# Kernel optimization log

Measured on AMD Instinct MI355X. Metric: run time of the kernel, lower is better.

The kernel has to match this reference:

```python
"""Hybrid bidirectional encoder trunk: DEPTH post-norm DeepNorm layers.

Token-mixing sub-layer: one combined input projection whose output columns are
partitioned into three parallel head groups that all read the same input:
  * Hyena order-2 gated long convolution (512 channels, 8 groups x 64): centred
    width-3 short conv on (v, x1, x2), bidirectional implicit filters of length
    SEQ from a Sin-FFN over sinusoidal position features times an exponential
    decay window, applied by FFT with zero padding to 2L;
  * differential attention (4 heads, q/k halves of dim 64, values of dim 128,
    rotary theta=10000 on the full q/k head dim, learned lambda, per-head RMS
    sub-norm, swept over 128-query blocks);
  * memory cross-attention (4 heads of dim 128) into 256 memory tokens.
Group outputs are concatenated (1536) and mapped by one output projection:
  x <- LayerNorm(alpha * x + mix(x)).
Channel sub-layer: gated MLP with a centred width-3 depthwise conv between the
up-projection and the SiLU gate:  x <- LayerNorm(alpha * x + ffn(x)).

Inputs: x (BATCH, SEQ, D_MODEL), mem (BATCH, 256, D_MODEL), per-layer weights
stacked on a leading DEPTH axis.  Output: (BATCH, SEQ, D_MODEL).
"""
import math
import jax
import jax.numpy as jnp
from jax import lax

D_MODEL = 1024
BATCH = 16
SEQ = 2048
DEPTH = 1

MEM_TOKENS = 256
HYENA_WIDTH = 512
HYENA_ORDER = 2
FILTER_EMB = 33
FILTER_HIDDEN = 64
FILTER_OUT_SCALE = 0.1
HYENA_TARGET = 1e-2
HYENA_FAST_DECAY_PCT = 0.3
HYENA_SLOW_DECAY_PCT = 1.5
HYENA_MIN_DECAY = math.log(HYENA_TARGET) / HYENA_FAST_DECAY_PCT
HYENA_MAX_DECAY = math.log(HYENA_TARGET) / HYENA_SLOW_DECAY_PCT
DIFF_HEADS = 4
DIFF_HEAD_DIM = 64
DIFF_WIDTH = DIFF_HEADS * 2 * DIFF_HEAD_DIM
MEM_HEADS = 4
MEM_HEAD_DIM = 128
MEM_WIDTH = MEM_HEADS * MEM_HEAD_DIM
MIX_WIDTH = HYENA_WIDTH + DIFF_WIDTH + MEM_WIDTH
IN_WIDTH = 3 * HYENA_WIDTH + 3 * DIFF_WIDTH + MEM_WIDTH
D_FF = 2816
SHORT_CONV = 3
ROPE_THETA = 10000.0
Q_BLOCK = 128
LN_EPS = 1e-5
RMS_EPS = 1e-5
DEEPNORM_ALPHA = (2.0 * DEPTH) ** 0.25
DEEPNORM_BETA = (8.0 * DEPTH) ** -0.25


def layer_norm(x, g, b):
    xf = x.astype(jnp.float32)
    mu = jnp.mean(xf, axis=-1, keepdims=True)
    xc = xf - mu
    var = jnp.mean(xc * xc, axis=-1, keepdims=True)
    return (xc * lax.rsqrt(var + LN_EPS) * g.astype(jnp.float32) + b.astype(jnp.float32)).astype(x.dtype)


def dwconv3(x, w, b):
    xp = jnp.pad(x, ((0, 0), (1, 1), (0, 0)))
    return xp[:, :-2] * w[0] + xp[:, 1:-1] * w[1] + xp[:, 2:] * w[2] + b


def rope_tables(seq_len, dim):
    inv_freq = ROPE_THETA ** (-jnp.arange(0, dim, 2, dtype=jnp.float32) / dim)
    ang = jnp.arange(seq_len, dtype=jnp.float32)[:, None] * inv_freq[None, :]
    ang = jnp.concatenate([ang, ang], axis=-1)
    return jnp.cos(ang), jnp.sin(ang)


def apply_rope(t, cos, sin):
    half = t.shape[-1] // 2
    tf = t.astype(jnp.float32)
    rot = jnp.concatenate([-tf[..., half:], tf[..., :half]], axis=-1)
    return (tf * cos + rot * sin).astype(t.dtype)


def hyena_filter_spectrum(seq_len, w1, b1, freq, w2, b2, w3):
    '''rfft of the bidirectional implicit filters laid out on 2L points: (L+1, ORDER, C).'''
    f32 = jnp.float32
    t = jnp.linspace(0.0, 1.0, seq_len, dtype=f32)[:, None]
    bands = (FILTER_EMB - 1) // 2
    fr = jnp.linspace(1e-4, bands - 1, bands, dtype=f32)[None, :]
    w = 2.0 * math.pi * jnp.arange(seq_len, dtype=f32)[:, None] / seq_len
    z = jnp.concatenate([t, jnp.cos(fr * w), -jnp.sin(fr * w)], axis=-1)
    freq = freq.astype(f32)
    h = jnp.sin(freq * (z @ w1.astype(f32) + b1.astype(f32)))
    h = jnp.sin(freq * (h @ w2.astype(f32) + b2.astype(f32)))
    h = h @ w3.astype(f32)
    deltas = jnp.abs(jnp.linspace(HYENA_MIN_DECAY, HYENA_MAX_DECAY, HYENA_WIDTH, dtype=f32))
    decay = jnp.exp(-t * deltas[None, :])
    h = h.reshape(seq_len, HYENA_ORDER, 2, HYENA_WIDTH) * decay[:, None, None, :]
    h_fwd, h_bwd = h[:, :, 0], h[:, :, 1]
    k = jnp.concatenate([h_fwd, jnp.zeros_like(h_fwd[:1]), h_bwd[:0:-1]], axis=0)
    return jnp.fft.rfft(k, axis=0)


def fft_long_conv(z, k_f, bias):
    L = z.shape[1]
    z_f = jnp.fft.rfft(z, n=2 * L, axis=1)
    y = jnp.fft.irfft(z_f * k_f[None], n=2 * L, axis=1)[:, :L]
    return y + z * bias


def hyena_mixer(u, conv_w, conv_b, k_f, bias):
    u = dwconv3(u, conv_w, conv_b).astype(jnp.float32)
    v, x1, x2 = jnp.split(u, 3, axis=-1)
    bias = bias.astype(jnp.float32)
    z = x1 * fft_long_conv(v, k_f[:, 0], bias[0])
    z = x2 * fft_long_conv(z, k_f[:, 1], bias[1])
    return z


def diff_attention(q, k, v, lam_params, subln_g, lambda_init):
    B, S = q.shape[0], q.shape[1]
    d = DIFF_HEAD_DIM
    cos, sin = rope_tables(S, d)
    q = apply_rope(jnp.transpose(q, (0, 2, 3, 1, 4)), cos, sin)
    k = apply_rope(jnp.transpose(k, (0, 2, 3, 1, 4)), cos, sin)
    v = jnp.transpose(v, (0, 2, 1, 3))
    lp = lam_params.astype(jnp.float32)
    lam = jnp.exp(jnp.sum(lp[0] * lp[1])) - jnp.exp(jnp.sum(lp[2] * lp[3])) + lambda_init
    scale = d ** -0.5
    n_blk = S // Q_BLOCK
    q_blocks = jnp.moveaxis(q.reshape(B, DIFF_HEADS, 2, n_blk, Q_BLOCK, d), 3, 0)

    def attend(q_blk):
        s = jnp.einsum('bhcqd,bhckd->bhcqk', q_blk, k).astype(jnp.float32) * scale
        p = jax.nn.softmax(s, axis=-1)
        a = p[:, :, 0] - lam * p[:, :, 1]
        return jnp.einsum('bhqk,bhke->bhqe', a.astype(v.dtype), v)

    o = lax.map(attend, q_blocks)
    o = jnp.moveaxis(o, 0, 2).reshape(B, DIFF_HEADS, S, 2 * d)
    of = o.astype(jnp.float32)
    of = of * lax.rsqrt(jnp.mean(of * of, axis=-1, keepdims=True) + RMS_EPS)
    of = of * subln_g.astype(jnp.float32) * (1.0 - lambda_init)
    return jnp.transpose(of, (0, 2, 1, 3)).reshape(B, S, DIFF_WIDTH).astype(v.dtype)


def memory_attention(q, mem, w_kv):
    B, S = q.shape[0], q.shape[1]
    M = mem.shape[1]
    q = q.reshape(B, S, MEM_HEADS, MEM_HEAD_DIM)
    kv = mem @ w_kv
    k, v = jnp.split(kv, 2, axis=-1)
    k = k.reshape(B, M, MEM_HEADS, MEM_HEAD_DIM)
    v = v.reshape(B, M, MEM_HEADS, MEM_HEAD_DIM)
    s = jnp.einsum('bshd,bmhd->bhsm', q, k).astype(jnp.float32) * (MEM_HEAD_DIM ** -0.5)
    p = jax.nn.softmax(s, axis=-1)
    o = jnp.einsum('bhsm,bmhd->bshd', p.astype(v.dtype), v)
    return o.reshape(B, S, MEM_WIDTH)


def setup_inputs(seed: int = 0) -> dict:
    key = jax.random.key(seed)
    ks = jax.random.split(key, 24)
    f32 = jnp.float32

    def nrm(k, shape, scale):
        return jax.random.normal(k, shape, f32) * scale

    L = DEPTH
    return {
        'x': nrm(ks[0], (BATCH, SEQ, D_MODEL), 1.0),
        'mem': nrm(ks[1], (BATCH, MEM_TOKENS, D_MODEL), 1.0),
        'w_in': nrm(ks[2], (L, D_MODEL, IN_WIDTH), D_MODEL ** -0.5),
        'hy_conv_w': nrm(ks[3], (L, SHORT_CONV, 3 * HYENA_WIDTH), SHORT_CONV ** -0.5),
        'hy_conv_b': nrm(ks[4], (L, 3 * HYENA_WIDTH), 0.02),
        'hy_w1': nrm(ks[5], (L, FILTER_EMB, FILTER_HIDDEN), FILTER_EMB ** -0.5),
        'hy_b1': nrm(ks[6], (L, FILTER_HIDDEN), 0.1),
        'hy_freq': 1.0 + nrm(ks[7], (L, FILTER_HIDDEN), 0.1),
        'hy_w2': nrm(ks[8], (L, FILTER_HIDDEN, FILTER_HIDDEN), FILTER_HIDDEN ** -0.5),
        'hy_b2': nrm(ks[9], (L, FILTER_HIDDEN), 0.1),
        'hy_w3': nrm(ks[10], (L, FILTER_HIDDEN, 2 * HYENA_ORDER * HYENA_WIDTH), FILTER_OUT_SCALE * FILTER_HIDDEN ** -0.5),
        'hy_bias': nrm(ks[11], (L, HYENA_ORDER, HYENA_WIDTH), 0.5),
        'diff_lambda': nrm(ks[12], (L, 4, DIFF_HEAD_DIM), 0.1),
        'diff_subln_g': 1.0 + nrm(ks[13], (L, 2 * DIFF_HEAD_DIM), 0.02),
        'mem_w_kv': nrm(ks[14], (L, D_MODEL, 2 * MEM_WIDTH), D_MODEL ** -0.5),
        'w_out': nrm(ks[15], (L, MIX_WIDTH, D_MODEL), DEEPNORM_BETA * MIX_WIDTH ** -0.5),
        'ln1_g': 1.0 + nrm(ks[16], (L, D_MODEL), 0.02),
        'ln1_b': nrm(ks[17], (L, D_MODEL), 0.02),
        'ffn_w_up': nrm(ks[18], (L, D_MODEL, 2 * D_FF), D_MODEL ** -0.5),
        'ffn_conv_w': nrm(ks[19], (L, SHORT_CONV, 2 * D_FF), SHORT_CONV ** -0.5),
        'ffn_conv_b': nrm(ks[20], (L, 2 * D_FF), 0.02),
        'ffn_w_down': nrm(ks[21], (L, D_FF, D_MODEL), DEEPNORM_BETA * D_FF ** -0.5),
        'ln2_g': 1.0 + nrm(ks[22], (L, D_MODEL), 0.02),
        'ln2_b': nrm(ks[23], (L, D_MODEL), 0.02),
    }


def reference(x, mem, w_in, hy_conv_w, hy_conv_b, hy_w1, hy_b1, hy_freq, hy_w2, hy_b2, hy_w3,
              hy_bias, diff_lambda, diff_subln_g, mem_w_kv, w_out, ln1_g, ln1_b,
              ffn_w_up, ffn_conv_w, ffn_conv_b, ffn_w_down, ln2_g, ln2_b):
    B, S = x.shape[0], x.shape[1]
    s1 = 3 * HYENA_WIDTH
    s2 = s1 + DIFF_WIDTH
    s3 = s2 + DIFF_WIDTH
    s4 = s3 + DIFF_WIDTH
    for l in range(DEPTH):
        lambda_init = 0.8 - 0.6 * math.exp(-0.3 * l)
        proj = x @ w_in[l]
        hy_u, dq, dk, dv, mq = jnp.split(proj, [s1, s2, s3, s4], axis=-1)
        k_f = hyena_filter_spectrum(S, hy_w1[l], hy_b1[l], hy_freq[l], hy_w2[l], hy_b2[l], hy_w3[l])
        y_h = hyena_mixer(hy_u, hy_conv_w[l], hy_conv_b[l], k_f, hy_bias[l]).astype(x.dtype)
        y_d = diff_attention(dq.reshape(B, S, DIFF_HEADS, 2, DIFF_HEAD_DIM),
                             dk.reshape(B, S, DIFF_HEADS, 2, DIFF_HEAD_DIM),
                             dv.reshape(B, S, DIFF_HEADS, 2 * DIFF_HEAD_DIM),
                             diff_lambda[l], diff_subln_g[l], lambda_init)
        y_m = memory_attention(mq, mem, mem_w_kv[l])
        mix = jnp.concatenate([y_h, y_d, y_m], axis=-1) @ w_out[l]
        x = layer_norm(DEEPNORM_ALPHA * x + mix, ln1_g[l], ln1_b[l])
        h = dwconv3(x @ ffn_w_up[l], ffn_conv_w[l], ffn_conv_b[l])
        g, u = jnp.split(h, 2, axis=-1)
        y = (jax.nn.silu(g) * u) @ ffn_w_down[l]
        x = layer_norm(DEEPNORM_ALPHA * x + y, ln2_g[l], ln2_b[l])
    return x
```

## Files before the change

kernel.hip:

```cpp
#include <hip/hip_runtime.h>
#include <hip/hip_cooperative_groups.h>
#include <cstdio>
#include <cstdint>
namespace cg = cooperative_groups;
#define LAS __attribute__((address_space(3)))
namespace pg8 {
#define PG8_LAS __attribute__((address_space(3)))
typedef unsigned short bf16_t;
typedef short bf16x8 __attribute__((ext_vector_type(8)));
typedef float f32x4 __attribute__((ext_vector_type(4)));
typedef unsigned u32x4 __attribute__((ext_vector_type(4)));
constexpr int BM = 256, BK = 64, HALF = 128, HTB = HALF * BK * 2  , STAGE_BYTES = 8 * HTB, NXCD = 8, WGM = 8;

__host__ __device__ __forceinline__ int lds_byte(int r, int c) { const int st = (r >> 4) * 2 + (c >> 5), rr = r & 15, cc = c & 31, ob = rr * 64 + cc * 2; return st * 1024 + (ob ^ (((ob >> 9) & 1) << 5)); }
__host__ __device__ __forceinline__ void stage_rc(int b, int& R, int& C) { const int st = b / 1024, sb = b % 1024, swz = sb ^ (((sb >> 9) & 1) << 5); R = (st >> 1) * 16 + swz / 64; C = (st & 1) * 32 + (swz % 64) / 2; }
__host__ __device__ __forceinline__ int perm32(int rho) { const int n = rho >> 4, i = rho & 15; return 8 * (i >> 2) + 4 * n + (i & 3); }

struct Unit { int pm, pn; };
struct Gemm { const bf16_t* A; const bf16_t* Bt; int M, N, K; };

struct StaticOrder {
    int nM, nN, nwg, G, c;
    __host__ __device__ void init(int M, int N, int G_, int c_) { nM = M / BM; nN = N / BM; nwg = nM * nN; G = G_; c = c_; }
    __host__ __device__ bool next(int i, Unit& u) const {
        const long L = (long)i * G + c; if (L >= nwg) return false;
        int wgid = (int)L; { const int q = nwg / NXCD, r = nwg % NXCD, xcd = wgid % NXCD, off = wgid / NXCD; wgid = (xcd < r ? xcd * (q + 1) : r * (q + 1) + (xcd - r) * q) + off; }
        const int nig = WGM * nN, gid = wgid / nig, fm = gid * WGM, gsz = (nM - fm) < WGM ? (nM - fm) : WGM;
        u.pm = fm + ((wgid % nig) % gsz); u.pn = (wgid % nig) / gsz; return true;
    }
    __device__ __forceinline__ void a_ready(const Unit&) const {}
    __device__ __forceinline__ void done(const Unit&) const {}
    __device__ __forceinline__ long a_off(const Unit& u, size_t tstep) const { return (long)((size_t)u.pm * tstep); }
};
template <class Epi, class Sched, bool ALIGN_EPI = false, bool SP2 = false>
__device__ __forceinline__ void gemm_phase(PG8_LAS unsigned char* lds, const Gemm g, const Sched& S, const Epi& E) {
    int tid_l = threadIdx.x; asm volatile("" : "+v"(tid_l)); const int tid = tid_l, wid = __builtin_amdgcn_readfirstlane(tid >> 6), lane = tid & 63, wr = wid >> 2, wc = wid & 3, fr = lane & 15, fq = lane >> 4;
    const int K = g.K, nt = K / BK;
    unsigned voffA[2], voffB[2];
#pragma unroll
    for (int i = 0; i < 2; ++i) { int R, C; stage_rc(tid * 16 + i * 8192, R, C); const int Rb = Epi::PERM ? ((R & ~31) + perm32(R & 31)) : R;
        voffA[i] = (unsigned)(R * K + C) * 2u; voffB[i] = (unsigned)(Rb * K + C) * 2u; }
    const size_t kstep = (size_t)(BK * 2);
    const size_t hstep = (size_t)HALF * K * 2;
    const size_t tstep = 2 * hstep;
    const unsigned ldsw = (unsigned)wid * 1024u;
    const int aoff = lds_byte(wr * 64 + fr, fq * 8), boff = lds_byte(wc * 32 + fr, fq * 8);
#define PG8_SA(b, h) (((b) * 2 + (h)) * HTB)
#define PG8_SB(b, h) ((4 + (b) * 2 + (h)) * HTB)
#define PG8_STAGE(bufoff, gbase, voff) do { _Pragma("unroll") for (int _i = 0; _i < 2; ++_i) \
        __builtin_amdgcn_global_load_lds((const unsigned*)((const char*)(gbase) + (voff)[_i]), (PG8_LAS unsigned*)(lds + (bufoff) + ldsw + _i * 8192), 16, 0, 0); } while (0)
#define PG8_LDA(dst, b, h) do { _Pragma("unroll") for (int m = 0; m < 4; ++m) _Pragma("unroll") for (int k = 0; k < 2; ++k) dst[m][k] = *(const PG8_LAS bf16x8*)(lds + PG8_SA(b, h) + aoff + m * 2048 + k * 1024); } while (0)
#define PG8_LDB(dst, b, h) do { _Pragma("unroll") for (int n = 0; n < 2; ++n) _Pragma("unroll") for (int k = 0; k < 2; ++k) dst[n][k] = *(const PG8_LAS bf16x8*)(lds + PG8_SB(b, h) + boff + n * 2048 + k * 1024); } while (0)
#define PG8_MMA(ai, bj, At, Bt) do { __builtin_amdgcn_s_setprio(1); _Pragma("unroll") for (int m = 0; m < 4; ++m) _Pragma("unroll") for (int n = 0; n < 2; ++n) _Pragma("unroll") for (int k = 0; k < 2; ++k) \
        acc[ai][bj][m][n] = __builtin_amdgcn_mfma_f32_16x16x32_bf16(Bt[n][k], At[m][k], acc[ai][bj][m][n], 0, 0, 0); __builtin_amdgcn_s_setprio(0); } while (0)
#define PG8_WAIT_V(n) asm volatile("s_waitcnt vmcnt(" #n ")" ::: "memory")
#define PG8_WAIT_L(n) asm volatile("s_waitcnt lgkmcnt(" #n ")" ::: "memory")
#define PG8_BAR __builtin_amdgcn_s_barrier()
#define PG8_SCHED __builtin_amdgcn_sched_barrier(0)
    Unit cur, nxt; int ui = 0;
    if (!S.next(0, cur)) return;
    f32x4 acc[2][2][4][2];
#pragma unroll
    for (int a = 0; a < 2; ++a)
#pragma unroll
        for (int b = 0; b < 2; ++b)
#pragma unroll
            for (int m = 0; m < 4; ++m)
#pragma unroll
                for (int n = 0; n < 2; ++n) acc[a][b][m][n] = (f32x4){0.f, 0.f, 0.f, 0.f};
    bf16x8 At[4][2], B0[2][2], B1[2][2];
    const char* cA = (const char*)g.A + S.a_off(cur, tstep); const char* cB = (const char*)g.Bt + (size_t)cur.pn * tstep;
    S.a_ready(cur);
    if constexpr (SP2) {
        PG8_STAGE(PG8_SB(0, 0), cB, voffB); PG8_STAGE(PG8_SB(0, 1), cB + hstep, voffB); PG8_STAGE(PG8_SA(0, 0), cA, voffA); PG8_STAGE(PG8_SA(0, 1), cA + hstep, voffA);
        if (wr == 1) PG8_BAR;
        PG8_WAIT_V(2); PG8_BAR;
        PG8_STAGE(PG8_SB(1, 0), cB + kstep, voffB); PG8_STAGE(PG8_SA(1, 0), cA + kstep, voffA); PG8_STAGE(PG8_SB(1, 1), cB + hstep + kstep, voffB);
        PG8_WAIT_V(6); PG8_BAR;
    } else {
        PG8_STAGE(PG8_SB(0, 0), cB, voffB); PG8_STAGE(PG8_SA(0, 0), cA, voffA); PG8_STAGE(PG8_SB(0, 1), cB + hstep, voffB); PG8_STAGE(PG8_SA(0, 1), cA + hstep, voffA);
        if (wr == 1) PG8_BAR;
        PG8_WAIT_V(4); PG8_BAR;
        PG8_STAGE(PG8_SB(1, 0), cB + kstep, voffB); PG8_STAGE(PG8_SA(1, 0), cA + kstep, voffA); PG8_STAGE(PG8_SB(1, 1), cB + hstep + kstep, voffB);
        PG8_WAIT_V(6); PG8_BAR;
    }
    for (;;) {
        const bool has_next = S.next(ui + 1, nxt);
        const char* nA = has_next ? (const char*)g.A + S.a_off(nxt, tstep) : cA; const char* nB = has_next ? (const char*)g.Bt + (size_t)nxt.pn * tstep : cB;
        for (int t = 0; t < nt; t += 2) {
            const bool last = (t == nt - 2);
            const char* a1 = cA + (size_t)(t + 1) * kstep;
            const char* a2 = last ? nA : cA + (size_t)(t + 2) * kstep; const char* b2 = last ? nB : cB + (size_t)(t + 2) * kstep;
            const char* a3 = a2 + kstep; const char* b3 = b2 + kstep;
            if (last && has_next) S.a_ready(nxt);
            if constexpr (SP2) {
            PG8_LDB(B0, 0, 0); PG8_LDB(B1, 0, 1); PG8_SCHED; PG8_LDA(At, 0, 0); PG8_STAGE(PG8_SA(1, 1), a1 + hstep, voffA);
            PG8_WAIT_V(8); PG8_WAIT_L(0); PG8_BAR; PG8_MMA(0, 0, At, B0); PG8_MMA(0, 1, At, B1); PG8_BAR; PG8_SCHED;
            PG8_LDA(At, 0, 1); PG8_STAGE(PG8_SB(0, 0), b2, voffB); PG8_STAGE(PG8_SB(0, 1), b2 + hstep, voffB); PG8_STAGE(PG8_SA(0, 0), a2, voffA);
            PG8_WAIT_V(8); PG8_WAIT_L(0); PG8_BAR; PG8_MMA(1, 0, At, B0); PG8_MMA(1, 1, At, B1); PG8_BAR; PG8_SCHED;
            PG8_LDB(B0, 1, 0); PG8_LDB(B1, 1, 1); PG8_SCHED; PG8_LDA(At, 1, 0); PG8_STAGE(PG8_SA(0, 1), a2 + hstep, voffA);
            PG8_WAIT_V(8); PG8_WAIT_L(0); PG8_BAR; PG8_MMA(0, 0, At, B0); PG8_MMA(0, 1, At, B1); PG8_BAR; PG8_SCHED;
            PG8_LDA(At, 1, 1); PG8_STAGE(PG8_SB(1, 0), b3, voffB); PG8_STAGE(PG8_SB(1, 1), b3 + hstep, voffB); PG8_STAGE(PG8_SA(1, 0), a3, voffA);
            PG8_WAIT_V(8); PG8_WAIT_L(0); PG8_BAR; PG8_MMA(1, 0, At, B0); PG8_MMA(1, 1, At, B1); PG8_BAR; PG8_SCHED;
            } else {
            PG8_LDB(B0, 0, 0); PG8_SCHED; PG8_LDA(At, 0, 0); PG8_STAGE(PG8_SA(1, 1), a1 + hstep, voffA);
            PG8_WAIT_L(8); PG8_BAR; PG8_WAIT_L(0); PG8_MMA(0, 0, At, B0); PG8_BAR; PG8_SCHED;
            PG8_LDB(B1, 0, 1); PG8_STAGE(PG8_SB(0, 0), b2, voffB);
            PG8_BAR; PG8_WAIT_L(0); PG8_MMA(0, 1, At, B1); PG8_BAR;
            PG8_LDA(At, 0, 1); PG8_STAGE(PG8_SA(0, 0), a2, voffA);
            PG8_BAR; PG8_WAIT_L(0); PG8_MMA(1, 0, At, B0); PG8_BAR; PG8_SCHED;
            PG8_STAGE(PG8_SB(0, 1), b2 + hstep, voffB);
            PG8_WAIT_V(6); PG8_BAR; PG8_MMA(1, 1, At, B1); PG8_BAR;
            PG8_LDB(B0, 1, 0); PG8_SCHED; PG8_LDA(At, 1, 0); PG8_STAGE(PG8_SA(0, 1), a2 + hstep, voffA);
            PG8_WAIT_L(8); PG8_BAR; PG8_WAIT_L(0); PG8_MMA(0, 0, At, B0); PG8_BAR; PG8_SCHED;
            PG8_LDB(B1, 1, 1); PG8_STAGE(PG8_SB(1, 0), b3, voffB);
            PG8_BAR; PG8_WAIT_L(0); PG8_MMA(0, 1, At, B1); PG8_BAR;
            PG8_LDA(At, 1, 1); PG8_STAGE(PG8_SA(1, 0), a3, voffA);
            PG8_BAR; PG8_WAIT_L(0); PG8_MMA(1, 0, At, B0); PG8_BAR; PG8_SCHED;
            PG8_STAGE(PG8_SB(1, 1), b3 + hstep, voffB);
            PG8_WAIT_V(6); PG8_BAR; PG8_MMA(1, 1, At, B1); PG8_BAR;
            }
        }
        if constexpr (ALIGN_EPI) { if (wr == 0) PG8_BAR; }
        if constexpr (!Epi::AFTER_DRAIN) { E(acc, cur, wr, wc, fr, fq); S.done(cur); }
        if (!has_next) break;
#pragma unroll
        for (int a = 0; a < 2; ++a)
#pragma unroll
            for (int b = 0; b < 2; ++b)
#pragma unroll
                for (int m = 0; m < 4; ++m)
#pragma unroll
                    for (int n = 0; n < 2; ++n) acc[a][b][m][n] = (f32x4){0.f, 0.f, 0.f, 0.f};
        cur = nxt; cA = nA; cB = nB; ++ui;
        if constexpr (ALIGN_EPI) { if (wr == 1) PG8_BAR; }
    }
    PG8_WAIT_V(0);
    if constexpr (!ALIGN_EPI) { if (wr == 0) PG8_BAR; }
    PG8_BAR;
    if constexpr (Epi::AFTER_DRAIN) { E.fused(acc, cur, wr, wc, fr, fq, lds, wid, lane); S.done(cur); }
#undef PG8_SA
#undef PG8_SB
#undef PG8_STAGE
#undef PG8_LDA
#undef PG8_LDB
#undef PG8_MMA
#undef PG8_WAIT_V
#undef PG8_WAIT_L
#undef PG8_BAR
#undef PG8_SCHED
}
}

using pg8::bf16_t; using pg8::bf16x8; using pg8::f32x4; using pg8::u32x4;
typedef float f32x16 __attribute__((ext_vector_type(16)));
typedef unsigned u32x2 __attribute__((ext_vector_type(2)));
typedef short bf16x4 __attribute__((ext_vector_type(4)));

constexpr int NB = 16, SEQ = 2048, DM = 1024, NT = NB * SEQ, MEMT = 256, NMT = NB * MEMT, HW = 512, INW = 3584, DFF = 2816, MIXW = 1536;
constexpr float ALPHA = 1.189207115002721f;
constexpr float LN_EPS = 1e-5f, RMS_EPS = 1e-5f;
constexpr int NTHR = 512, NWAVE = 8;
constexpr int LDS_BYTES = 151552;

constexpr size_t MiB = 1048576;
constexpr size_t WS_WALL = 0;
// ... 67 lines not shown
#pragma unroll
    for (int k = 0; k < 8; ++k) v[k] = X[padi(base + S * k)];
}
template <int S> FFT_FN void st8(fftbuf_t X, int tid, const cplx (&v)[8]) {
    const int base = (tid / S) * 8 * S + (tid % S);
#pragma unroll
    for (int k = 0; k < 8; ++k) X[padi(base + S * k)] = v[k];
}
#ifndef FFT_HOST
template <int S> FFT_FN void twid_fill(fftbuf_t TW, int tid) {
    constexpr int P = (S == 512) ? 0 : (S == 64) ? 1 : 2;
    const int j = tid % S; const float rev = (float)j * (1.0f / (8.0f * S));
    const cplx w1 = mk2(cos2pi(rev), -sin2pi(rev)), w2 = cmul(w1, w1), w4 = cmul(w2, w2);
    TW[(3 * P + 0) * 512 + tid] = w1; TW[(3 * P + 1) * 512 + tid] = w2; TW[(3 * P + 2) * 512 + tid] = w4;
}
template <int S, bool INV> FFT_FN void twidL(cplx (&v)[8], fftbuf_t TW, int tid) {
    constexpr int P = (S == 512) ? 0 : (S == 64) ? 1 : 2;
    cplx w1 = TW[(3 * P + 0) * 512 + tid], w2 = TW[(3 * P + 1) * 512 + tid], w4 = TW[(3 * P + 2) * 512 + tid];
    if (INV) { w1.y = -w1.y; w2.y = -w2.y; w4.y = -w4.y; }
    const cplx w3 = cmul(w2, w1), w5 = cmul(w4, w1), w6 = cmul(w4, w2), w7 = cmul(w4, w3);
    v[1] = cmul(v[1], w1); v[2] = cmul(v[2], w2); v[3] = cmul(v[3], w3); v[4] = cmul(v[4], w4);
    v[5] = cmul(v[5], w5); v[6] = cmul(v[6], w6); v[7] = cmul(v[7], w7);
}
FFT_FN void fft_fwdL(fftbuf_t X, fftbuf_t TW, int tid, cplx (&v)[8]) {
    dft8<false>(v); twidL<512, false>(v, TW, tid); st8<512>(X, tid, v); FFT_SYNC();
    ld8<64>(X, tid, v); dft8<false>(v); twidL<64, false>(v, TW, tid); st8<64>(X, tid, v); FFT_SYNC();
    ld8<8>(X, tid, v); dft8<false>(v); twidL<8, false>(v, TW, tid); st8<8>(X, tid, v); FFT_SYNC();
    ld8<1>(X, tid, v); dft8<false>(v);
}
FFT_FN void fft_invL(fftbuf_t X, fftbuf_t TW, int tid, cplx (&v)[8]) {
    dft8<true>(v); st8<1>(X, tid, v); FFT_SYNC();
    ld8<8>(X, tid, v); twidL<8, true>(v, TW, tid); dft8<true>(v); st8<8>(X, tid, v); FFT_SYNC();
    ld8<64>(X, tid, v); twidL<64, true>(v, TW, tid); dft8<true>(v); st8<64>(X, tid, v); FFT_SYNC();
    ld8<512>(X, tid, v); twidL<512, true>(v, TW, tid); dft8<true>(v);
}
FFT_FN void fft_fwd(fftbuf_t X, int tid, cplx (&v)[8]) {
    dft8<false>(v); twid<512, false>(v, tid); st8<512>(X, tid, v); FFT_SYNC();
    ld8<64>(X, tid, v); dft8<false>(v); twid<64, false>(v, tid); st8<64>(X, tid, v); FFT_SYNC();
    ld8<8>(X, tid, v); dft8<false>(v); twid<8, false>(v, tid); st8<8>(X, tid, v); FFT_SYNC();
    ld8<1>(X, tid, v); dft8<false>(v);
}
FFT_FN void fft_inv(fftbuf_t X, int tid, cplx (&v)[8]) {
    dft8<true>(v); st8<1>(X, tid, v); FFT_SYNC();
    ld8<8>(X, tid, v); twid<8, true>(v, tid); dft8<true>(v); st8<8>(X, tid, v); FFT_SYNC();
    ld8<64>(X, tid, v); twid<64, true>(v, tid); dft8<true>(v); st8<64>(X, tid, v); FFT_SYNC();
    ld8<512>(X, tid, v); twid<512, true>(v, tid); dft8<true>(v);
}
#endif

struct OneUnit { int pm, pn; bool on;
    __device__ __forceinline__ bool next(int i, pg8::Unit& u) const { if (!on || i > 0) return false; u.pm = pm; u.pn = pn; return true; }
    __device__ __forceinline__ void a_ready(const pg8::Unit&) const {}
    __device__ __forceinline__ void done(const pg8::Unit&) const {}
    __device__ __forceinline__ long a_off(const pg8::Unit& u, size_t tstep) const { return (long)((size_t)u.pm * tstep); } };

struct EpiB {
    static constexpr bool PERM = true, AFTER_DRAIN = false;
    bf16_t* O; int ldc;
    __device__ __forceinline__ void operator()(const f32x4 (&acc)[2][2][4][2], const pg8::Unit& u, int wr, int wc, int fr, int fq) const {
        const int row0 = u.pm * 256 + wr * 64 + fr, col0 = u.pn * 256 + wc * 32 + 8 * fq;
#pragma unroll
        for (int ai = 0; ai < 2; ++ai)
#pragma unroll
            for (int m = 0; m < 4; ++m) { bf16_t* rowp = O + (size_t)(row0 + ai * 128 + m * 16) * ldc + col0;
#pragma unroll
                for (int bj = 0; bj < 2; ++bj) { const f32x4 v0 = acc[ai][bj][m][0], v1 = acc[ai][bj][m][1];
                    u32x4 w; w.x = pk2(v0[0], v0[1]); w.y = pk2(v0[2], v0[3]); w.z = pk2(v1[0], v1[1]); w.w = pk2(v1[2], v1[3]);
                    *(u32x4*)(rowp + bj * 128) = w; } }
    }
};
struct EpiRope {
    static constexpr bool PERM = true, AFTER_DRAIN = false;
    bf16_t* O; const float2* rope;
    __device__ __forceinline__ void operator()(const f32x4 (&acc)[2][2][4][2], const pg8::Unit& u, int wr, int wc, int fr, int fq) const {
        const int row0 = u.pm * 256 + wr * 64 + fr, col0 = u.pn * 256 + wc * 32 + 8 * fq;
        const bool rot = u.pn < 4;
#pragma unroll
        for (int ai = 0; ai < 2; ++ai)
#pragma unroll
            for (int m = 0; m < 4; ++m) { const int row = row0 + ai * 128 + m * 16; bf16_t* rowp = O + (size_t)row * MIXW + col0;
#pragma unroll
                for (int bj = 0; bj < 2; ++bj) { f32x4 v0 = acc[ai][bj][m][0], v1 = acc[ai][bj][m][1];
                    if (rot) { const int pos = row & (SEQ - 1), i0 = ((col0 + bj * 128) & 63) >> 1;
                        const f32x4* rp = (const f32x4*)(rope + pos * 32 + i0); const f32x4 r0 = rp[0], r1 = rp[1];
                        f32x4 o0, o1;
                        o0[0] = v0[0] * r0[0] - v0[1] * r0[1]; o0[1] = v0[1] * r0[0] + v0[0] * r0[1];
                        o0[2] = v0[2] * r0[2] - v0[3] * r0[3]; o0[3] = v0[3] * r0[2] + v0[2] * r0[3];
                        o1[0] = v1[0] * r1[0] - v1[1] * r1[1]; o1[1] = v1[1] * r1[0] + v1[0] * r1[1];
                        o1[2] = v1[2] * r1[2] - v1[3] * r1[3]; o1[3] = v1[3] * r1[2] + v1[2] * r1[3];
                        v0 = o0; v1 = o1; }
                    u32x4 w; w.x = pk2(v0[0], v0[1]); w.y = pk2(v0[2], v0[3]); w.z = pk2(v1[0], v1[1]); w.w = pk2(v1[2], v1[3]);
                    *(u32x4*)(rowp + bj * 128) = w; } }
    }
};
struct EpiRes {
    static constexpr bool PERM = false, AFTER_DRAIN = false;
    const float* X; float* O;
    __device__ __forceinline__ void operator()(const f32x4 (&acc)[2][2][4][2], const pg8::Unit& u, int wr, int wc, int fr, int fq) const {
        const int row0 = u.pm * 256 + wr * 64 + fr, col0 = u.pn * 256 + wc * 32 + 4 * fq;
#pragma unroll
        for (int ai = 0; ai < 2; ++ai)
#pragma unroll
            for (int m = 0; m < 4; ++m) { const size_t ro = (size_t)(row0 + ai * 128 + m * 16) * DM;
#pragma unroll
                for (int bj = 0; bj < 2; ++bj)
#pragma unroll
                    for (int n = 0; n < 2; ++n) { const int c = col0 + bj * 128 + 16 * n;
                        const f32x4 xv = *(const f32x4*)(X + ro + c); *(f32x4*)(O + ro + c) = acc[ai][bj][m][n] + xv * ALPHA; } }
    }
};
struct EpiRes2 {
    static constexpr bool PERM = false, AFTER_DRAIN = false;
    const float* R; float* O; const float2* stat; const float* g; const float* b;
    __device__ __forceinline__ void operator()(const f32x4 (&acc)[2][2][4][2], const pg8::Unit& u, int wr, int wc, int fr, int fq) const {
        const int row0 = u.pm * 256 + wr * 64 + fr, col0 = u.pn * 256 + wc * 32 + 4 * fq;
#pragma unroll
        for (int bj = 0; bj < 2; ++bj)
#pragma unroll
            for (int n = 0; n < 2; ++n) { const int c = col0 + bj * 128 + 16 * n;
                const f32x4 gv = *(const f32x4*)(g + c), bv = *(const f32x4*)(b + c);
#pragma unroll
                for (int ai = 0; ai < 2; ++ai)
#pragma unroll
                    for (int m = 0; m < 4; ++m) { const int row = row0 + ai * 128 + m * 16; const float2 st = stat[row];
                        const size_t off = (size_t)row * DM + c; const f32x4 r1 = *(const f32x4*)(R + off);
                        const f32x4 x1 = (r1 - st.x) * st.y * gv + bv; *(f32x4*)(O + off) = acc[ai][bj][m][n] + x1 * ALPHA; } }
    }
};


struct RevOrder : pg8::StaticOrder {
    __device__ __forceinline__ bool next(int i, pg8::Unit& u) const { const int rounds = (nwg + G - 1) / G; if (i >= rounds) return false; return pg8::StaticOrder::next(rounds - 1 - i, u); }
};
constexpr int CWL_OFF = 131072 + 1024 + 8192;
struct FfnOrder : pg8::StaticOrder {
    const float* cw; const float* cb; LAS unsigned char* lds; mutable int cnt;
    __device__ __forceinline__ long a_off(const pg8::Unit& u, size_t) const { return ((long)u.pm * 254 - 1) * (long)(DM * 2); }
    __device__ __forceinline__ void a_ready(const pg8::Unit& u) const {
        const int tid = threadIdx.x, w = __builtin_amdgcn_readfirstlane(tid >> 6), lane = tid & 63, buf = cnt & 1; ++cnt;
        const float* src = (w < 3) ? cw + (size_t)w * (2 * DFF) : (w < 6) ? cw + (size_t)(w - 3) * (2 * DFF) + DFF : (w == 6) ? cb : cb + DFF;
        src += u.pn * 128 + lane * 4;
        if (lane < 32) __builtin_amdgcn_global_load_lds((const unsigned*)src, (LAS unsigned*)(lds + CWL_OFF + buf * 4096 + w * 512), 16, 0, 0);
    }
};
constexpr int FFN_MT = 130;
constexpr int XCH_OFF = 131072 + 1024;
__device__ __forceinline__ float dpp_ror1(float v)  { return __int_as_float(__builtin_amdgcn_update_dpp(0, __float_as_int(v), 0x121, 0xF, 0xF, false)); }
__device__ __forceinline__ float dpp_ror15(float v) { return __int_as_float(__builtin_amdgcn_update_dpp(0, __float_as_int(v), 0x12F, 0xF, 0xF, false)); }
struct EpiFfn {
    static constexpr bool PERM = true, AFTER_DRAIN = false;
    bf16_t* ACT; LAS unsigned char* lds; mutable int ecnt;
    __device__ __forceinline__ void operator()(const f32x4 (&acc)[2][2][4][2], const pg8::Unit& u, int wr, int wc, int fr, int fq) const {
        LAS float* XC = (LAS float*)(lds + XCH_OFF);
        const LAS float* WL = (const LAS float*)(lds + CWL_OFF + (ecnt & 1) * 4096); ++ecnt;
        const int colw = wc * 32 + 8 * fq;
        if (fr == 0 || fr == 15) {
            const int edge = (fr == 15) ? 1 : 0, m = (fr == 15) ? 3 : 0;
#pragma unroll
            for (int ai = 0; ai < 2; ++ai)
#pragma unroll
                for (int bj = 0; bj < 2; ++bj)
#pragma unroll
                    for (int n = 0; n < 2; ++n) { const f32x4 v = (m == 0) ? acc[ai][bj][0][n] : acc[ai][bj][3][n];
                        *(LAS f32x4*)(XC + ((ai * 2 + wr) * 2 + edge) * 256 + bj * 128 + colw + 4 * n) = v; }
        }
        asm volatile("s_waitcnt lgkmcnt(0)" ::: "memory"); __builtin_amdgcn_s_barrier(); asm volatile("" ::: "memory");
        const int slot0 = wr * 64 + fr, row_base = u.pm * 254 - 1;
#pragma unroll
        for (int bj = 0; bj < 2; ++bj) {
            const int gc = (u.pn * 256 + bj * 128 + colw) >> 1;
            const LAS float* wl = WL + ((bj * 128 + colw) >> 1);
            f32x4 wg[3], wu[3];
#pragma unroll
            for (int j = 0; j < 3; ++j) { wg[j] = *(const LAS f32x4*)(wl + j * 128); wu[j] = *(const LAS f32x4*)(wl + (3 + j) * 128); }
            const f32x4 bg = *(const LAS f32x4*)(wl + 6 * 128), bu = *(const LAS f32x4*)(wl + 7 * 128);
#pragma unroll
            for (int ai = 0; ai < 2; ++ai) {
                const int gidx = ai * 2 + wr;
                f32x4 pe[2], ne[2];
#pragma unroll
                for (int n = 0; n < 2; ++n) {
                    pe[n] = (gidx > 0) ? *(const LAS f32x4*)(XC + (((gidx - 1) * 2) + 1) * 256 + bj * 128 + colw + 4 * n) : (f32x4){0.f, 0.f, 0.f, 0.f};
                    ne[n] = (gidx < 3) ? *(const LAS f32x4*)(XC + (((gidx + 1) * 2) + 0) * 256 + bj * 128 + colw + 4 * n) : (f32x4){0.f, 0.f, 0.f, 0.f}; }
#pragma unroll
                for (int m = 0; m < 4; ++m) {
                    const int slot = ai * 128 + slot0 + m * 16, row = row_base + slot, t = row & (SEQ - 1);
                    f32x4 hv[2];
#pragma unroll
                    for (int n = 0; n < 2; ++n) {
                        const f32x4 cur = acc[ai][bj][m][n], prv = acc[ai][bj][m == 0 ? 0 : m - 1][n], nxt = acc[ai][bj][m == 3 ? 3 : m + 1][n];
                        f32x4 up, dn;
#pragma unroll
                        for (int e = 0; e < 4; ++e) { up[e] = dpp_ror1(fr == 15 ? prv[e] : cur[e]); dn[e] = dpp_ror15(fr == 0 ? nxt[e] : cur[e]); }
                        if (m == 0 && fr == 0) up = pe[n];
                        if (m == 3 && fr == 15) dn = ne[n];
                        if (t == 0) up = (f32x4){0.f, 0.f, 0.f, 0.f};
                        if (t == SEQ - 1) dn = (f32x4){0.f, 0.f, 0.f, 0.f};
                        const f32x4 w0 = n ? wu[0] : wg[0], w1 = n ? wu[1] : wg[1], w2 = n ? wu[2] : wg[2], bb = n ? bu : bg;
                        hv[n] = w0 * up + w1 * cur + w2 * dn + bb; }
                    if (slot >= 1 && slot <= 254 && row < NT) {
                        float o[4];
#pragma unroll
                        for (int e = 0; e < 4; ++e) { const float g = hv[0][e]; o[e] = g * __builtin_amdgcn_rcpf(1.0f + __expf(-g)) * hv[1][e]; }
                        u32x2 w; w.x = pk2(o[0], o[1]); w.y = pk2(o[2], o[3]);
                        *(u32x2*)(ACT + (size_t)row * DFF + gc) = w; }
                }
            }
        }
    }
};

__device__ __forceinline__ int win_row(int n) {
    if (n < 1536) return 1536 + n;
    if (n < 2560) { const int q = n - 1536, blk = q >> 6, d = q & 63; return blk * 64 + 2 * (d & 31) + (d >> 5); }
    if (n < 3072) return 512 + n;
    return n - 2048;
}
template <int MODE> __device__ __forceinline__ void p0_transpose_item(const float* W, int K, int N, bf16_t* WT, LAS float* scr, int item, int lane) {
    const int nblk = N / 32, kb = item / nblk, nb = item % nblk, k0 = 64 * kb, n0 = 32 * nb;
#pragma unroll 8
    for (int i = 0; i < 32; ++i) { const int kk = 2 * i + (lane >> 5); scr[kk * 33 + (lane & 31)] = W[(size_t)(k0 + kk) * N + n0 + (lane & 31)]; }
    LDS_WAIT(); asm volatile("" ::: "memory");
    const int c = lane & 7;
#pragma unroll
    for (int j = 0; j < 4; ++j) { const int n = (lane >> 3) + 8 * j; const LAS float* s = scr + (8 * c) * 33 + n;
        u32x4 o; o.x = pk2(s[0 * 33], s[1 * 33]); o.y = pk2(s[2 * 33], s[3 * 33]); o.z = pk2(s[4 * 33], s[5 * 33]); o.w = pk2(s[6 * 33], s[7 * 33]);
        const int nn = n0 + n; const int dr = (MODE == 1) ? win_row(nn) : (MODE == 2) ? ((nn < DFF) ? ((nn >> 2) * 8 + (nn & 3)) : (((nn - DFF) >> 2) * 8 + 4 + ((nn - DFF) & 3))) : nn;
        *(u32x4*)(WT + (size_t)dr * K + k0 + 8 * c) = o; }
    LDS_WAIT(); asm volatile("" ::: "memory");
}
__device__ __forceinline__ void cvt_rows(const float* src, bf16_t* dst, size_t n8, int gw, int ngw, int lane) {
    const size_t stride = (size_t)ngw * 64;
    for (size_t i = (size_t)gw * 64 + lane; i < n8; i += 4 * stride) {
        f32x4 a[4], c[4];
#pragma unroll
        for (int u = 0; u < 4; ++u) { const size_t k = i + u * stride; if (k < n8) { a[u] = ((const f32x4*)src)[2 * k]; c[u] = ((const f32x4*)src)[2 * k + 1]; } }
#pragma unroll
        for (int u = 0; u < 4; ++u) { const size_t k = i + u * stride; if (k < n8) {
            u32x4 w; w.x = pk2(a[u][0], a[u][1]); w.y = pk2(a[u][2], a[u][3]); w.z = pk2(c[u][0], c[u][1]); w.w = pk2(c[u][2], c[u][3]);
            ((u32x4*)dst)[k] = w; } }
    }
}
__device__ __forceinline__ void p0_filter_item(const float* w1, const float* b1, const float* fq, const float* w2, const float* b2, const float* w3, float* HTD, int item, int lane) {
    const int t0 = 2 * (item >> 2), ih = item & 3; float h2v[2], tl[2];
    const float fql = fq[lane], b1l = b1[lane], b2l = b2[lane];
#pragma unroll
    for (int tt = 0; tt < 2; ++tt) { const int t = t0 + tt; tl[tt] = (float)t * (1.0f / 2047.0f);
        const float w = 6.283185307179586f * (float)t / 2048.0f;
        float zk = 0.f;
        if (lane == 0) zk = tl[tt];
        else if (lane <= 16) { const float fr = 1e-4f + (float)(lane - 1) * ((15.0f - 1e-4f) / 15.0f); zk = cosf(fr * w); }
        else if (lane <= 32) { const float fr = 1e-4f + (float)(lane - 17) * ((15.0f - 1e-4f) / 15.0f); zk = -sinf(fr * w); }
        float a = b1l;
#pragma unroll 11
        for (int k = 0; k < 33; ++k) a += __shfl(zk, k) * w1[k * 64 + lane];
        const float h1 = sinf(fql * a);
        float a2 = b2l;
#pragma unroll 16
// ... 311 lines not shown
__device__ __forceinline__ XcdBarrier xcd_barrier_post(unsigned* bar, volatile LAS unsigned* st) {
    XcdBarrier b; b.bar = bar; b.x = xb_xcc_id(); b.st = st;
    if (threadIdx.x == 0) (void)xb_add(&bar[XB_XCNT(b.x)], 1u);
    return b;
}
__device__ __forceinline__ void xcd_barrier_complete(unsigned* bar, unsigned x, unsigned& nloc, unsigned& nx) {
    const unsigned G = gridDim.x * gridDim.y * gridDim.z;
    unsigned sum, cnt, mine, sp = 0u;
    for (;;) {
        sum = 0u; cnt = 0u; mine = 0u;
#pragma unroll
        for (unsigned j = 0; j < 16; ++j) { const unsigned c = xb_ld(&bar[XB_XCNT(j)]); sum += c; cnt += (c > 0u) ? 1u : 0u; mine = (j == x) ? c : mine; }
        if (sum == G) break;
        __builtin_amdgcn_s_sleep(1);
        if ((++sp & 255u) == 0u) { if (xb_ld(&bar[XB_TMO])) break; if (sp > XB_SPIN_CAP) { atomicAdd(&bar[XB_TMO], 1u); break; } }
    }
    nloc = mine > 0u ? mine : 1u; nx = cnt > 0u ? cnt : 1u;
}

__device__ __forceinline__ void xcd_barrier(const XcdBarrier& b) {
    asm volatile("s_waitcnt vmcnt(0)" ::: "memory");
    __syncthreads();
    if (threadIdx.x == 0) {
        unsigned* bar = b.bar;
        __builtin_amdgcn_s_waitcnt(0);
        unsigned nloc = b.st[0], nx = b.st[1];
        if (nloc == 0u) { xcd_barrier_complete(bar, b.x, nloc, nx); b.st[0] = nloc; b.st[1] = nx; }
        const unsigned old = xb_add(&bar[XB_XSUB(b.x)], 1u);
        const unsigned gen = old / nloc;
        if (old + 1u == (gen + 1u) * nloc) {
            __builtin_amdgcn_fence(__ATOMIC_RELEASE, "agent");
            asm volatile("s_waitcnt vmcnt(0)" ::: "memory");
            const unsigned og = xb_add(&bar[XB_TOP], 1u);
            const unsigned tg = og / nx;
            if (og + 1u == (tg + 1u) * nx) xb_add(&bar[XB_TOPGEN], 1u);
            else XB_SPIN(xb_ld(&bar[XB_TOPGEN]) == tg, bar);
            __builtin_amdgcn_fence(__ATOMIC_ACQUIRE, "agent");
            xb_add(&bar[XB_XGEN(b.x)], 1u);
            asm volatile("s_waitcnt vmcnt(0)" ::: "memory");
        } else {
            XB_SPIN(xb_ld(&bar[XB_XGEN(b.x)]) == gen, bar);
            __builtin_amdgcn_fence(__ATOMIC_ACQUIRE, "agent");
            asm volatile("s_waitcnt vmcnt(0)" ::: "memory");
        }
    }
    __syncthreads();
}

#ifndef PH_MASK
#define PH_MASK 0xFFFFFF
#endif
#define PH(k) ((PH_MASK >> (k)) & 1)
#ifndef G5ORDER
#define G5ORDER pg8::StaticOrder
#endif
#ifndef REP_P0
#define REP_P0 1
#endif
#ifndef REP_G1
#define REP_G1 1
#endif
#ifndef REP_DIFF
#define REP_DIFF 1
#endif
#ifndef REP_HY
#define REP_HY 1
#endif
#ifndef REP_MEM
#define REP_MEM 1
#endif
#ifndef REP_G3
#define REP_G3 1
#endif
#ifndef REP_G4
#define REP_G4 1
#endif
#ifndef REP_LN1
#define REP_LN1 1
#endif
struct Args { const float* in[24]; float* out; unsigned char* ws; };
__global__ void __launch_bounds__(NTHR, 2) hybrid_fwd(Args a) {
    extern __shared__ __attribute__((aligned(16))) unsigned char smem[];
    LAS unsigned char* lds = (LAS unsigned char*)smem;
    cg::grid_group grid = cg::this_grid();
    volatile LAS unsigned* bst = (volatile LAS unsigned*)(lds + 131072 + 64);
    if (threadIdx.x < 2) bst[threadIdx.x] = 0u;
    __syncthreads();
    const XcdBarrier bar = xcd_barrier_post((unsigned*)(a.ws + WS_BAR), bst);
    const int G = gridDim.x;
#define NEWPHASE() int tid_ = threadIdx.x, cu_ = blockIdx.x; asm volatile("" : "+v"(tid_)); asm volatile("" : "+s"(cu_)); const int tid = tid_, cu = cu_; (void)tid; (void)cu;
    unsigned char* ws = a.ws;
    bf16_t* WALL = (bf16_t*)(ws + WS_WALL); bf16_t* XB = (bf16_t*)(ws + WS_XB); bf16_t* MEMB = (bf16_t*)(ws + WS_MEMB); bf16_t* WKV = (bf16_t*)(ws + WS_WKV);
    bf16_t* QKM = (bf16_t*)(ws + WS_QKM); bf16_t* HT = (bf16_t*)(ws + WS_HT); bf16_t* KMEM = (bf16_t*)(ws + WS_KMEM); bf16_t* VMT = (bf16_t*)(ws + WS_VMT);
    float2* KF = (float2*)(ws + WS_KF); bf16_t* MIX = (bf16_t*)(ws + WS_MIX); float2* STAT = (float2*)(ws + WS_STAT);
    bf16_t* X1B = (bf16_t*)(ws + WS_X1B); bf16_t* HH = (bf16_t*)(ws + WS_HH); bf16_t* ACT = (bf16_t*)(ws + WS_ACT);

    for (int rep = 0; rep < REP_P0; ++rep) { NEWPHASE(); if (PH(0)) p0_prep(a.in, ws, lds, tid); }
    if (a.ws == nullptr) grid.sync();
    xcd_barrier(bar);

    for (int rep = 0; rep < REP_G1; ++rep) {
    if (PH(1)) { NEWPHASE(); pg8::Gemm g{XB, WALL, NT, 1536, DM}; pg8::StaticOrder S; S.init(g.M, g.N, G, cu);
      EpiRope E{QKM, (const float2*)(ws + WS_ROPE)};
      pg8::gemm_phase<EpiRope, pg8::StaticOrder, true, true>(lds, g, S, E); }
    if (PH(2)) { NEWPHASE(); pg8::Gemm g{WALL + (size_t)1536 * DM, XB, 2048, NT, DM}; pg8::StaticOrder S; S.init(g.M, g.N, G, cu);
      EpiB E{HT, NT};
      pg8::gemm_phase<EpiB, pg8::StaticOrder, true, true>(lds, g, S, E); }
// ... 81 lines not shown
```

Baseline: 1.707 ms.

## Store FFN activation in K-blocked layout and batch residual epilogue loads

```diff
diff --git a/kernel.hip b/kernel.hip
--- a/kernel.hip
+++ b/kernel.hip
@@ -31,18 +31,22 @@
     __device__ __forceinline__ void a_ready(const Unit&) const {}
     __device__ __forceinline__ void done(const Unit&) const {}
     __device__ __forceinline__ long a_off(const Unit& u, size_t tstep) const { return (long)((size_t)u.pm * tstep); }
+    __device__ __forceinline__ int lda(int K) const { return K; }
+    __device__ __forceinline__ size_t kstep_a() const { return (size_t)(BK * 2); }
 };
 template <class Epi, class Sched, bool ALIGN_EPI = false, bool SP2 = false>
 __device__ __forceinline__ void gemm_phase(PG8_LAS unsigned char* lds, const Gemm g, const Sched& S, const Epi& E) {
     int tid_l = threadIdx.x; asm volatile("" : "+v"(tid_l)); const int tid = tid_l, wid = __builtin_amdgcn_readfirstlane(tid >> 6), lane = tid & 63, wr = wid >> 2, wc = wid & 3, fr = lane & 15, fq = lane >> 4;
     const int K = g.K, nt = K / BK;
     unsigned voffA[2], voffB[2];
+    const int lda = S.lda(K);
 #pragma unroll
     for (int i = 0; i < 2; ++i) { int R, C; stage_rc(tid * 16 + i * 8192, R, C); const int Rb = Epi::PERM ? ((R & ~31) + perm32(R & 31)) : R;
-        voffA[i] = (unsigned)(R * K + C) * 2u; voffB[i] = (unsigned)(Rb * K + C) * 2u; }
+        voffA[i] = (unsigned)(R * lda + C) * 2u; voffB[i] = (unsigned)(Rb * K + C) * 2u; }
     const size_t kstep = (size_t)(BK * 2);
     const size_t hstep = (size_t)HALF * K * 2;
     const size_t tstep = 2 * hstep;
+    const size_t kstepA = S.kstep_a(), hstepA = (size_t)HALF * lda * 2, tstepA = 2 * hstepA;
     const unsigned ldsw = (unsigned)wid * 1024u;
     const int aoff = lds_byte(wr * 64 + fr, fq * 8), boff = lds_byte(wc * 32 + fr, fq * 8);
 #define PG8_SA(b, h) (((b) * 2 + (h)) * HTB)
@@ -69,41 +73,41 @@
 #pragma unroll
                 for (int n = 0; n < 2; ++n) acc[a][b][m][n] = (f32x4){0.f, 0.f, 0.f, 0.f};
     bf16x8 At[4][2], B0[2][2], B1[2][2];
-    const char* cA = (const char*)g.A + S.a_off(cur, tstep); const char* cB = (const char*)g.Bt + (size_t)cur.pn * tstep;
+    const char* cA = (const char*)g.A + S.a_off(cur, tstepA); const char* cB = (const char*)g.Bt + (size_t)cur.pn * tstep;
     S.a_ready(cur);
     if constexpr (SP2) {
-        PG8_STAGE(PG8_SB(0, 0), cB, voffB); PG8_STAGE(PG8_SB(0, 1), cB + hstep, voffB); PG8_STAGE(PG8_SA(0, 0), cA, voffA); PG8_STAGE(PG8_SA(0, 1), cA + hstep, voffA);
+        PG8_STAGE(PG8_SB(0, 0), cB, voffB); PG8_STAGE(PG8_SB(0, 1), cB + hstep, voffB); PG8_STAGE(PG8_SA(0, 0), cA, voffA); PG8_STAGE(PG8_SA(0, 1), cA + hstepA, voffA);
         if (wr == 1) PG8_BAR;
         PG8_WAIT_V(2); PG8_BAR;
-        PG8_STAGE(PG8_SB(1, 0), cB + kstep, voffB); PG8_STAGE(PG8_SA(1, 0), cA + kstep, voffA); PG8_STAGE(PG8_SB(1, 1), cB + hstep + kstep, voffB);
+        PG8_STAGE(PG8_SB(1, 0), cB + kstep, voffB); PG8_STAGE(PG8_SA(1, 0), cA + kstepA, voffA); PG8_STAGE(PG8_SB(1, 1), cB + hstep + kstep, voffB);
         PG8_WAIT_V(6); PG8_BAR;
     } else {
-        PG8_STAGE(PG8_SB(0, 0), cB, voffB); PG8_STAGE(PG8_SA(0, 0), cA, voffA); PG8_STAGE(PG8_SB(0, 1), cB + hstep, voffB); PG8_STAGE(PG8_SA(0, 1), cA + hstep, voffA);
+        PG8_STAGE(PG8_SB(0, 0), cB, voffB); PG8_STAGE(PG8_SA(0, 0), cA, voffA); PG8_STAGE(PG8_SB(0, 1), cB + hstep, voffB); PG8_STAGE(PG8_SA(0, 1), cA + hstepA, voffA);
         if (wr == 1) PG8_BAR;
         PG8_WAIT_V(4); PG8_BAR;
-        PG8_STAGE(PG8_SB(1, 0), cB + kstep, voffB); PG8_STAGE(PG8_SA(1, 0), cA + kstep, voffA); PG8_STAGE(PG8_SB(1, 1), cB + hstep + kstep, voffB);
+        PG8_STAGE(PG8_SB(1, 0), cB + kstep, voffB); PG8_STAGE(PG8_SA(1, 0), cA + kstepA, voffA); PG8_STAGE(PG8_SB(1, 1), cB + hstep + kstep, voffB);
         PG8_WAIT_V(6); PG8_BAR;
     }
     for (;;) {
         const bool has_next = S.next(ui + 1, nxt);
-        const char* nA = has_next ? (const char*)g.A + S.a_off(nxt, tstep) : cA; const char* nB = has_next ? (const char*)g.Bt + (size_t)nxt.pn * tstep : cB;
+        const char* nA = has_next ? (const char*)g.A + S.a_off(nxt, tstepA) : cA; const char* nB = has_next ? (const char*)g.Bt + (size_t)nxt.pn * tstep : cB;
         for (int t = 0; t < nt; t += 2) {
             const bool last = (t == nt - 2);
-            const char* a1 = cA + (size_t)(t + 1) * kstep;
-            const char* a2 = last ? nA : cA + (size_t)(t + 2) * kstep; const char* b2 = last ? nB : cB + (size_t)(t + 2) * kstep;
-            const char* a3 = a2 + kstep; const char* b3 = b2 + kstep;
+            const char* a1 = cA + (size_t)(t + 1) * kstepA;
+            const char* a2 = last ? nA : cA + (size_t)(t + 2) * kstepA; const char* b2 = last ? nB : cB + (size_t)(t + 2) * kstep;
+            const char* a3 = a2 + kstepA; const char* b3 = b2 + kstep;
             if (last && has_next) S.a_ready(nxt);
             if constexpr (SP2) {
-            PG8_LDB(B0, 0, 0); PG8_LDB(B1, 0, 1); PG8_SCHED; PG8_LDA(At, 0, 0); PG8_STAGE(PG8_SA(1, 1), a1 + hstep, voffA);
+            PG8_LDB(B0, 0, 0); PG8_LDB(B1, 0, 1); PG8_SCHED; PG8_LDA(At, 0, 0); PG8_STAGE(PG8_SA(1, 1), a1 + hstepA, voffA);
             PG8_WAIT_V(8); PG8_WAIT_L(0); PG8_BAR; PG8_MMA(0, 0, At, B0); PG8_MMA(0, 1, At, B1); PG8_BAR; PG8_SCHED;
             PG8_LDA(At, 0, 1); PG8_STAGE(PG8_SB(0, 0), b2, voffB); PG8_STAGE(PG8_SB(0, 1), b2 + hstep, voffB); PG8_STAGE(PG8_SA(0, 0), a2, voffA);
             PG8_WAIT_V(8); PG8_WAIT_L(0); PG8_BAR; PG8_MMA(1, 0, At, B0); PG8_MMA(1, 1, At, B1); PG8_BAR; PG8_SCHED;
-            PG8_LDB(B0, 1, 0); PG8_LDB(B1, 1, 1); PG8_SCHED; PG8_LDA(At, 1, 0); PG8_STAGE(PG8_SA(0, 1), a2 + hstep, voffA);
+            PG8_LDB(B0, 1, 0); PG8_LDB(B1, 1, 1); PG8_SCHED; PG8_LDA(At, 1, 0); PG8_STAGE(PG8_SA(0, 1), a2 + hstepA, voffA);
             PG8_WAIT_V(8); PG8_WAIT_L(0); PG8_BAR; PG8_MMA(0, 0, At, B0); PG8_MMA(0, 1, At, B1); PG8_BAR; PG8_SCHED;
             PG8_LDA(At, 1, 1); PG8_STAGE(PG8_SB(1, 0), b3, voffB); PG8_STAGE(PG8_SB(1, 1), b3 + hstep, voffB); PG8_STAGE(PG8_SA(1, 0), a3, voffA);
             PG8_WAIT_V(8); PG8_WAIT_L(0); PG8_BAR; PG8_MMA(1, 0, At, B0); PG8_MMA(1, 1, At, B1); PG8_BAR; PG8_SCHED;
             } else {
-            PG8_LDB(B0, 0, 0); PG8_SCHED; PG8_LDA(At, 0, 0); PG8_STAGE(PG8_SA(1, 1), a1 + hstep, voffA);
+            PG8_LDB(B0, 0, 0); PG8_SCHED; PG8_LDA(At, 0, 0); PG8_STAGE(PG8_SA(1, 1), a1 + hstepA, voffA);
             PG8_WAIT_L(8); PG8_BAR; PG8_WAIT_L(0); PG8_MMA(0, 0, At, B0); PG8_BAR; PG8_SCHED;
             PG8_LDB(B1, 0, 1); PG8_STAGE(PG8_SB(0, 0), b2, voffB);
             PG8_BAR; PG8_WAIT_L(0); PG8_MMA(0, 1, At, B1); PG8_BAR;
@@ -111,7 +115,7 @@
             PG8_BAR; PG8_WAIT_L(0); PG8_MMA(1, 0, At, B0); PG8_BAR; PG8_SCHED;
             PG8_STAGE(PG8_SB(0, 1), b2 + hstep, voffB);
             PG8_WAIT_V(6); PG8_BAR; PG8_MMA(1, 1, At, B1); PG8_BAR;
-            PG8_LDB(B0, 1, 0); PG8_SCHED; PG8_LDA(At, 1, 0); PG8_STAGE(PG8_SA(0, 1), a2 + hstep, voffA);
+            PG8_LDB(B0, 1, 0); PG8_SCHED; PG8_LDA(At, 1, 0); PG8_STAGE(PG8_SA(0, 1), a2 + hstepA, voffA);
             PG8_WAIT_L(8); PG8_BAR; PG8_WAIT_L(0); PG8_MMA(0, 0, At, B0); PG8_BAR; PG8_SCHED;
             PG8_LDB(B1, 1, 1); PG8_STAGE(PG8_SB(1, 0), b3, voffB);
             PG8_BAR; PG8_WAIT_L(0); PG8_MMA(0, 1, At, B1); PG8_BAR;
@@ -285,7 +289,9 @@
     __device__ __forceinline__ bool next(int i, pg8::Unit& u) const { if (!on || i > 0) return false; u.pm = pm; u.pn = pn; return true; }
     __device__ __forceinline__ void a_ready(const pg8::Unit&) const {}
     __device__ __forceinline__ void done(const pg8::Unit&) const {}
-    __device__ __forceinline__ long a_off(const pg8::Unit& u, size_t tstep) const { return (long)((size_t)u.pm * tstep); } };
+    __device__ __forceinline__ long a_off(const pg8::Unit& u, size_t tstep) const { return (long)((size_t)u.pm * tstep); }
+    __device__ __forceinline__ int lda(int K) const { return K; }
+    __device__ __forceinline__ size_t kstep_a() const { return 128; } };
 
 struct EpiB {
     static constexpr bool PERM = true, AFTER_DRAIN = false;
@@ -332,14 +338,22 @@
     __device__ __forceinline__ void operator()(const f32x4 (&acc)[2][2][4][2], const pg8::Unit& u, int wr, int wc, int fr, int fq) const {
         const int row0 = u.pm * 256 + wr * 64 + fr, col0 = u.pn * 256 + wc * 32 + 4 * fq;
 #pragma unroll
-        for (int ai = 0; ai < 2; ++ai)
-#pragma unroll
-            for (int m = 0; m < 4; ++m) { const size_t ro = (size_t)(row0 + ai * 128 + m * 16) * DM;
+        for (int ai = 0; ai < 2; ++ai) {
+            f32x4 xv[4][2][2];
+#pragma unroll
+            for (int m = 0; m < 4; ++m)
 #pragma unroll
                 for (int bj = 0; bj < 2; ++bj)
 #pragma unroll
-                    for (int n = 0; n < 2; ++n) { const int c = col0 + bj * 128 + 16 * n;
-                        const f32x4 xv = *(const f32x4*)(X + ro + c); *(f32x4*)(O + ro + c) = acc[ai][bj][m][n] + xv * ALPHA; } }
+                    for (int n = 0; n < 2; ++n) xv[m][bj][n] = *(const f32x4*)(X + (size_t)(row0 + ai * 128 + m * 16) * DM + col0 + bj * 128 + 16 * n);
+            asm volatile("" ::: "memory");
+#pragma unroll
+            for (int m = 0; m < 4; ++m)
+#pragma unroll
+                for (int bj = 0; bj < 2; ++bj)
+#pragma unroll
+                    for (int n = 0; n < 2; ++n) *(f32x4*)(O + (size_t)(row0 + ai * 128 + m * 16) * DM + col0 + bj * 128 + 16 * n) = acc[ai][bj][m][n] + xv[m][bj][n] * ALPHA;
+        }
     }
 };
 struct EpiRes2 {
@@ -348,20 +362,30 @@
     __device__ __forceinline__ void operator()(const f32x4 (&acc)[2][2][4][2], const pg8::Unit& u, int wr, int wc, int fr, int fq) const {
         const int row0 = u.pm * 256 + wr * 64 + fr, col0 = u.pn * 256 + wc * 32 + 4 * fq;
 #pragma unroll
-        for (int bj = 0; bj < 2; ++bj)
-#pragma unroll
-            for (int n = 0; n < 2; ++n) { const int c = col0 + bj * 128 + 16 * n;
-                const f32x4 gv = *(const f32x4*)(g + c), bv = *(const f32x4*)(b + c);
-#pragma unroll
-                for (int ai = 0; ai < 2; ++ai)
-#pragma unroll
-                    for (int m = 0; m < 4; ++m) { const int row = row0 + ai * 128 + m * 16; const float2 st = stat[row];
-                        const size_t off = (size_t)row * DM + c; const f32x4 r1 = *(const f32x4*)(R + off);
-                        const f32x4 x1 = (r1 - st.x) * st.y * gv + bv; *(f32x4*)(O + off) = acc[ai][bj][m][n] + x1 * ALPHA; } }
+        for (int ai = 0; ai < 2; ++ai)
+#pragma unroll
+            for (int bj = 0; bj < 2; ++bj) {
+                f32x4 rv[4][2], gv[2], bv[2]; float2 st[4];
+#pragma unroll
+                for (int m = 0; m < 4; ++m) { const int row = row0 + ai * 128 + m * 16; st[m] = stat[row];
+#pragma unroll
+                    for (int n = 0; n < 2; ++n) rv[m][n] = *(const f32x4*)(R + (size_t)row * DM + col0 + bj * 128 + 16 * n); }
+#pragma unroll
+                for (int n = 0; n < 2; ++n) { gv[n] = *(const f32x4*)(g + col0 + bj * 128 + 16 * n); bv[n] = *(const f32x4*)(b + col0 + bj * 128 + 16 * n); }
+                asm volatile("" ::: "memory");
+#pragma unroll
+                for (int m = 0; m < 4; ++m)
+#pragma unroll
+                    for (int n = 0; n < 2; ++n) { const f32x4 x1 = (rv[m][n] - st[m].x) * st[m].y * gv[n] + bv[n];
+                        *(f32x4*)(O + (size_t)(row0 + ai * 128 + m * 16) * DM + col0 + bj * 128 + 16 * n) = acc[ai][bj][m][n] + x1 * ALPHA; }
+            }
     }
 };
 
-
+struct KbOrder : pg8::StaticOrder {
+    __device__ __forceinline__ int lda(int) const { return 64; }
+    __device__ __forceinline__ size_t kstep_a() const { return (size_t)NT * 64 * 2; }
+};
 struct RevOrder : pg8::StaticOrder {
     __device__ __forceinline__ bool next(int i, pg8::Unit& u) const { const int rounds = (nwg + G - 1) / G; if (i >= rounds) return false; return pg8::StaticOrder::next(rounds - 1 - i, u); }
 };
@@ -436,7 +460,7 @@
 #pragma unroll
                         for (int e = 0; e < 4; ++e) { const float g = hv[0][e]; o[e] = g * __builtin_amdgcn_rcpf(1.0f + __expf(-g)) * hv[1][e]; }
                         u32x2 w; w.x = pk2(o[0], o[1]); w.y = pk2(o[2], o[3]);
-                        *(u32x2*)(ACT + (size_t)row * DFF + gc) = w; }
+                        *(u32x2*)(ACT + ((size_t)(gc >> 6) * NT + row) * 64 + (gc & 63)) = w; }
                 }
             }
         }
@@ -854,7 +878,7 @@
 #endif
 #define PH(k) ((PH_MASK >> (k)) & 1)
 #ifndef G5ORDER
-#define G5ORDER pg8::StaticOrder
+#define G5ORDER KbOrder
 #endif
 #ifndef REP_P0
 #define REP_P0 1
```

After: 1.697 ms. No clear change (-0.6%).
